# Performance work log

Hardware: AMD Instinct MI355X
Metric: run time of the kernel (lower is better)

## Reference

```python
"""Hybrid bidirectional encoder trunk: DEPTH post-norm (DeepNorm) layers.

Each layer:
  token-mixing sublayer (parallel branches on the same normalised residual h):
    one combined input projection h @ w_in -> [q | k | v | pool-in | gate_A | gate_B]
    branch A: 2-D neighbourhood attention over the (ROWS x GRID_W) token grid,
              window min(8,ROWS) x 16 clamped at borders, learned per-head 2-D relative bias
    branch B: multi-scale centred mean pooling (windows 2/4/8/16 per channel group,
              cumulative-sum form) minus identity, per-group linear map, per-channel scale
    each branch projected to D_MODEL, merged by per-channel sigmoid gates from h,
    one output projection; h <- LN(alpha*h + out)
  channel-mixing sublayer: gated MLP with centred depthwise conv (width 3) before GELU,
    plus per-layer input embedding p[i] projected to D_MODEL and gated by sigmoid(h W);
    h <- LN(alpha*h + ffn + ple)
Inputs: x (BATCH, SEQ, D_MODEL), p (DEPTH, BATCH, SEQ, 256), stacked per-layer weights.
Output: (BATCH, SEQ, D_MODEL).
"""
import jax, jax.numpy as jnp
from jax import lax
import numpy as np

D_MODEL = 1024
BATCH = 8
SEQ = 2048
DEPTH = 4

GRID_W = 64
N_HEADS = 8
HEAD_DIM = 64
D_ATTN = N_HEADS * HEAD_DIM
KH_MAX = 8
KW = 16
Q_BLOCK = KW
K_BLOCK = 2 * KW
POOL_WINDOWS = (2, 4, 8, 16)
POOL_GROUPS = len(POOL_WINDOWS)
D_POOL = 512
POOL_GROUP_DIM = D_POOL // POOL_GROUPS
D_FF = 2816
CONV_W = 3
PLE_DIM = 256
N_PROJ = 3 * D_ATTN + D_POOL + 2 * D_MODEL
ALPHA = (2 * DEPTH) ** 0.25
BETA = (8 * DEPTH) ** -0.25
LN_EPS = 1e-5
NEG_INF = -1e30


def layer_norm(x, g, b):
    xf = x.astype(jnp.float32)
    mu = jnp.mean(xf, axis=-1, keepdims=True)
    xc = xf - mu
    var = jnp.mean(xc * xc, axis=-1, keepdims=True)
    y = xc * lax.rsqrt(var + LN_EPS)
    return (y * g.astype(jnp.float32) + b.astype(jnp.float32)).astype(x.dtype)


def neighbourhood_attention(q, k, v, rpb):
    b, s, _ = q.shape
    rows = s // GRID_W
    kh = min(KH_MAX, rows)

    def to_grid(t):
        return t.reshape(b, rows, GRID_W, N_HEADS, HEAD_DIM).transpose(0, 3, 1, 2, 4)

    q, k, v = to_grid(q), to_grid(k), to_grid(v)
    r = np.arange(rows)
    row_start = np.clip(r - kh // 2, 0, rows - kh)
    row_idx = row_start[:, None] + np.arange(kh)
    k_rows = k[:, :, row_idx]
    v_rows = v[:, :, row_idx]
    row_off = row_idx - r[:, None] + KH_MAX - 1
    scale = HEAD_DIM ** -0.5
    outs = []
    for c0q in range(0, GRID_W, Q_BLOCK):
        c0k = int(np.clip(c0q - KW // 2, 0, GRID_W - K_BLOCK))
        qc = c0q + np.arange(Q_BLOCK)
        kc = c0k + np.arange(K_BLOCK)
        col_start = np.clip(qc - KW // 2, 0, GRID_W - KW)
        valid = (kc[None, :] >= col_start[:, None]) & (kc[None, :] < col_start[:, None] + KW)
        col_off = np.clip(kc[None, :] - qc[:, None], -(KW - 1), KW - 1) + KW - 1
        bias = rpb[:, row_off[:, None, :, None], col_off[None, :, None, :]]
        qb = q[:, :, :, c0q:c0q + Q_BLOCK]
        kb = k_rows[:, :, :, :, c0k:c0k + K_BLOCK]
        vb = v_rows[:, :, :, :, c0k:c0k + K_BLOCK]
        sc = jnp.einsum('bhrqd,bhrikd->bhrqik', qb, kb).astype(jnp.float32) * scale + bias.astype(jnp.float32)
        sc = jnp.where(valid[:, None, :], sc, NEG_INF)
        pr = jax.nn.softmax(sc.reshape(b, N_HEADS, rows, Q_BLOCK, kh * K_BLOCK), axis=-1)
        pr = pr.reshape(sc.shape).astype(v.dtype)
        outs.append(jnp.einsum('bhrqik,bhrikd->bhrqd', pr, vb))
    o = jnp.concatenate(outs, axis=3)
    return o.transpose(0, 2, 3, 1, 4).reshape(b, s, D_ATTN)


def multiscale_pool(u):
    b, s, _ = u.shape
    uf = u.astype(jnp.float32)
    cs = jnp.concatenate([jnp.zeros((b, 1, D_POOL), jnp.float32), jnp.cumsum(uf, axis=1)], axis=1)
    t = np.arange(s)
    outs = []
    for g, w in enumerate(POOL_WINDOWS):
        lo = np.clip(t - w // 2, 0, s)
        hi = np.clip(t + w // 2, 0, s)
        cnt = (hi - lo).astype(np.float32)
        sl = slice(g * POOL_GROUP_DIM, (g + 1) * POOL_GROUP_DIM)
        csg = cs[:, :, sl]
        mean = (csg[:, hi] - csg[:, lo]) / cnt[None, :, None]
        outs.append(mean - uf[:, :, sl])
    return jnp.concatenate(outs, axis=-1).astype(u.dtype)


def dwconv_centred(h, w, bias):
    s = h.shape[1]
    pad = CONV_W // 2
    hp = jnp.pad(h, ((0, 0), (pad, CONV_W - 1 - pad), (0, 0)))
    y = hp[:, 0:s] * w[0]
    for j in range(1, CONV_W):
        y = y + hp[:, j:j + s] * w[j]
    return y + bias


def setup_inputs(seed: int = 0) -> dict:
    key = jax.random.key(seed)
    ks = jax.random.split(key, 24)
    f32 = jnp.float32
    nrm = lambda k, shape, sc: jax.random.normal(k, shape, f32) * sc
    L, D = DEPTH, D_MODEL
    w_in = jnp.concatenate([
        nrm(ks[0], (L, D, D_ATTN), D ** -0.5),
        nrm(ks[1], (L, D, D_ATTN), D ** -0.5),
        nrm(ks[2], (L, D, D_ATTN), D ** -0.5 * BETA),
        nrm(ks[3], (L, D, D_POOL), D ** -0.5),
        nrm(ks[4], (L, D, 2 * D), D ** -0.5),
    ], axis=-1)
    return {
        "x": jax.random.normal(ks[5], (BATCH, SEQ, D), f32),
        "p": jax.random.normal(ks[6], (DEPTH, BATCH, SEQ, PLE_DIM), f32),
        "ln_in_g": 1.0 + nrm(ks[7], (D,), 0.02),
        "ln_in_b": nrm(ks[8], (D,), 0.02),
        "w_in": w_in,
        "b_in": nrm(ks[9], (L, N_PROJ), 0.01),
        "rpb": nrm(ks[10], (L, N_HEADS, 2 * KH_MAX - 1, 2 * KW - 1), 0.02),
        "w_attn_out": nrm(ks[11], (L, D_ATTN, D), D_ATTN ** -0.5 * BETA),
        "pool_w": nrm(ks[12], (L, POOL_GROUPS, POOL_GROUP_DIM, POOL_GROUP_DIM), POOL_GROUP_DIM ** -0.5),
        "pool_scale": 1.0 + nrm(ks[13], (L, D_POOL), 0.02),
        "w_pool_out": nrm(ks[14], (L, D_POOL, D), D_POOL ** -0.5 * BETA),
        "w_mix_out": nrm(ks[15], (L, D, D), D ** -0.5 * BETA),
        "ln1_g": 1.0 + nrm(ks[16], (L, D), 0.02),
        "ln1_b": nrm(ks[17], (L, D), 0.02),
        "w_up": nrm(ks[18], (L, D, 2 * D_FF), D ** -0.5),
        "conv_w": nrm(ks[19], (L, CONV_W, D_FF), CONV_W ** -0.5),
        "conv_b": nrm(ks[20], (L, D_FF), 0.01),
        "w_down": nrm(ks[21], (L, D_FF, D), D_FF ** -0.5 * BETA),
        "w_ple_gate": nrm(ks[22], (L, D, D), D ** -0.5),
        "w_ple_proj": nrm(ks[23], (L, PLE_DIM, D), PLE_DIM ** -0.5 * BETA),
        "ln2_g": 1.0 + nrm(jax.random.fold_in(key, 100), (L, D), 0.02),
        "ln2_b": nrm(jax.random.fold_in(key, 101), (L, D), 0.02),
    }


def reference(x, p, ln_in_g, ln_in_b, w_in, b_in, rpb, w_attn_out, pool_w, pool_scale,
              w_pool_out, w_mix_out, ln1_g, ln1_b, w_up, conv_w, conv_b, w_down,
              w_ple_gate, w_ple_proj, ln2_g, ln2_b):
    b, s, _ = x.shape
    splits = [D_ATTN, 2 * D_ATTN, 3 * D_ATTN, 3 * D_ATTN + D_POOL, 3 * D_ATTN + D_POOL + D_MODEL]
    h = layer_norm(x, ln_in_g, ln_in_b)
    for i in range(DEPTH):
        proj = h @ w_in[i] + b_in[i]
        q, k, v, u_pool, g_a, g_b = jnp.split(proj, splits, axis=-1)
        y_attn = neighbourhood_attention(q, k, v, rpb[i]) @ w_attn_out[i]
        pooled = multiscale_pool(u_pool).reshape(b, s, POOL_GROUPS, POOL_GROUP_DIM)
        pooled = jnp.einsum('bsgc,gcd->bsgd', pooled, pool_w[i]).reshape(b, s, D_POOL) * pool_scale[i]
        y_pool = pooled @ w_pool_out[i]
        merged = jax.nn.sigmoid(g_a) * y_attn + jax.nn.sigmoid(g_b) * y_pool
        h = layer_norm(ALPHA * h + merged @ w_mix_out[i], ln1_g[i], ln1_b[i])
        h_val, h_gate = jnp.split(h @ w_up[i], 2, axis=-1)
        act = jax.nn.gelu(dwconv_centred(h_gate, conv_w[i], conv_b[i]), approximate=False)
        ffn = (act * h_val) @ w_down[i]
        ple = jax.nn.sigmoid(h @ w_ple_gate[i]) * (p[i] @ w_ple_proj[i])
        h = layer_norm(ALPHA * h + ffn + ple, ln2_g[i], ln2_b[i])
    return h
```

## Files before the change

### kernel.hip

```cpp
#include <hip/hip_runtime.h>
#include <cstdio>
#include <cstdint>

#define LAS __attribute__((address_space(3)))
typedef _Float16 f16;
typedef _Float16 f16x8 __attribute__((ext_vector_type(8)));
typedef _Float16 f16x4 __attribute__((ext_vector_type(4)));
typedef _Float16 f16x2 __attribute__((ext_vector_type(2)));
typedef float f32x4 __attribute__((ext_vector_type(4)));
typedef float f32x2 __attribute__((ext_vector_type(2)));
typedef unsigned u32x4 __attribute__((ext_vector_type(4)));
typedef unsigned u32x2 __attribute__((ext_vector_type(2)));

constexpr int DM = 1024, NB = 8, SEQ = 2048, M = NB * SEQ, DEPTH = 4, NH = 8, HD = 64, DA = 512, DP = 512, DFF = 2816, PLE = 256, NPROJ = 4096;
constexpr int GW = 64, ROWS = SEQ / GW;
constexpr float ALPHA = 1.681792830507429f;
constexpr float LN_EPS = 1e-5f;
constexpr int NWAVES = 8, NTHREADS = 512;

constexpr size_t MiB = 1u << 20;
constexpr size_t WS_CTL = 0, CTL_ZERO_BYTES = 1 * MiB;
constexpr size_t WS_W = 4 * MiB;
constexpr size_t W_IN = WS_W, W_A = WS_W + 8 * MiB, W_PC = WS_W + 9 * MiB, W_MIX = WS_W + 10 * MiB, W_UP = WS_W + 12 * MiB, W_D = WS_W + 23 * MiB, W_G = WS_W + 29 * MiB, W_P = WS_W + 31 * MiB;
constexpr size_t WS_H16 = 36 * MiB, WS_P16 = 68 * MiB, WS_PLE = 76 * MiB, WS_BIG = 108 * MiB;
constexpr size_t B_Q = WS_BIG, B_K = WS_BIG + 16 * MiB, B_U = WS_BIG + 32 * MiB, B_VT = WS_BIG + 48 * MiB, B_SG = WS_BIG + 64 * MiB, B_ATT = WS_BIG + 128 * MiB, B_PD = WS_BIG + 144 * MiB, B_MRG = WS_BIG + 160 * MiB;
constexpr size_t B_VAL = WS_BIG, B_GATE = WS_BIG + 88 * MiB;
constexpr size_t WS_END = 300 * MiB;
constexpr int CW_BAR = 4096;

constexpr int RING_BYTES = 131072, LDSCTL_OFF = RING_BYTES, MISC_OFF = LDSCTL_OFF + 320, LDS_BYTES = 147456;

#define VM_WAIT() asm volatile("s_waitcnt vmcnt(0)" ::: "memory")
#define LDS_WAIT() asm volatile("s_waitcnt lgkmcnt(0)" ::: "memory")

#define XB_TMO      128
#define XB_XCNT(j)  (256  + 64 * (j))
#define XB_XSUB(j)  (1280 + 64 * (j))
#define XB_XGEN(j)  (2304 + 64 * (j))
#define XB_TOP      3328
#define XB_TOPGEN   3392
#define XCD_BAR_WORDS 3456
#define XB_SPIN_CAP (1u << 20)
__device__ __forceinline__ unsigned xb_ld(unsigned* p)              { return __hip_atomic_load(p, __ATOMIC_RELAXED, __HIP_MEMORY_SCOPE_AGENT); }
__device__ __forceinline__ unsigned xb_add(unsigned* p, unsigned v) { return __hip_atomic_fetch_add(p, v, __ATOMIC_RELAXED, __HIP_MEMORY_SCOPE_AGENT); }
__device__ __forceinline__ unsigned xb_xcc_id() { return (unsigned)__builtin_amdgcn_s_getreg((3 << 11) | 20) & 0xFu; }
#define XB_SPIN(cond, bar) do { unsigned _sp = 0; while (cond) { __builtin_amdgcn_s_sleep(1); \
    if ((++_sp & 255u) == 0u) { if (xb_ld(&(bar)[XB_TMO])) break; if (_sp > XB_SPIN_CAP) { atomicAdd(&(bar)[XB_TMO], 1u); break; } } } } while (0)
struct XcdBarrier { unsigned* bar; unsigned x; volatile LAS unsigned* st; };
__device__ __forceinline__ XcdBarrier xcd_barrier_post(unsigned* bar, volatile LAS unsigned* st) {
    XcdBarrier b; b.bar = bar; b.x = xb_xcc_id(); b.st = st;
    if (threadIdx.x == 0) (void)xb_add(&bar[XB_XCNT(b.x)], 1u);
    return b;
}
__device__ __forceinline__ void xcd_barrier_complete(unsigned* bar, unsigned x, unsigned& nloc, unsigned& nx) {
    const unsigned G = gridDim.x * gridDim.y * gridDim.z;
    unsigned sum, cnt, mine, sp = 0u;
    for (;;) {
        sum = 0u; cnt = 0u; mine = 0u;
#pragma unroll
        for (unsigned j = 0; j < 16; ++j) { const unsigned c = xb_ld(&bar[XB_XCNT(j)]); sum += c; cnt += (c > 0u) ? 1u : 0u; mine = (j == x) ? c : mine; }
        if (sum == G) break;
        __builtin_amdgcn_s_sleep(1);
        if ((++sp & 255u) == 0u) { if (xb_ld(&bar[XB_TMO])) break; if (sp > XB_SPIN_CAP) { atomicAdd(&bar[XB_TMO], 1u); break; } }
    }
    nloc = mine > 0u ? mine : 1u; nx = cnt > 0u ? cnt : 1u;
}
__device__ __forceinline__ void xcd_barrier(const XcdBarrier& b) {
    asm volatile("s_waitcnt vmcnt(0)" ::: "memory");
    __syncthreads();
    if (threadIdx.x == 0) {
        unsigned* bar = b.bar;
        __builtin_amdgcn_s_waitcnt(0);
        unsigned nloc = b.st[0], nx = b.st[1];
        if (nloc == 0u) { xcd_barrier_complete(bar, b.x, nloc, nx); b.st[0] = nloc; b.st[1] = nx; }
        const unsigned old = xb_add(&bar[XB_XSUB(b.x)], 1u);
        const unsigned gen = old / nloc;
        if (old + 1u == (gen + 1u) * nloc) {
            __builtin_amdgcn_fence(__ATOMIC_RELEASE, "agent");
            asm volatile("s_waitcnt vmcnt(0)" ::: "memory");
            const unsigned og = xb_add(&bar[XB_TOP], 1u);
            const unsigned tg = og / nx;
            if (og + 1u == (tg + 1u) * nx) xb_add(&bar[XB_TOPGEN], 1u);
            else XB_SPIN(xb_ld(&bar[XB_TOPGEN]) == tg, bar);
            __builtin_amdgcn_fence(__ATOMIC_ACQUIRE, "agent");
            xb_add(&bar[XB_XGEN(b.x)], 1u);
            asm volatile("s_waitcnt vmcnt(0)" ::: "memory");
        } else {
            XB_SPIN(xb_ld(&bar[XB_XGEN(b.x)]) == gen, bar);
            __builtin_amdgcn_fence(__ATOMIC_ACQUIRE, "agent");
            asm volatile("s_waitcnt vmcnt(0)" ::: "memory");
        }
    }
    __syncthreads();
}

namespace pg8 {
constexpr int BM = 256, BK = 64, HALF = 128, HTB = HALF * BK * 2, NXCD = 8, WGM = 8;
__host__ __device__ __forceinline__ int lds_byte(int r, int c) { const int st = (r >> 4) * 2 + (c >> 5), rr = r & 15, cc = c & 31, ob = rr * 64 + cc * 2; return st * 1024 + (ob ^ (((ob >> 9) & 1) << 5)); }
__host__ __device__ __forceinline__ void stage_rc(int b, int& R, int& C) { const int st = b / 1024, sb = b % 1024, swz = sb ^ (((sb >> 9) & 1) << 5); R = (st >> 1) * 16 + swz / 64; C = (st & 1) * 32 + (swz % 64) / 2; }
__host__ __device__ __forceinline__ int perm32(int rho) { const int n = rho >> 4, i = rho & 15; return 8 * (i >> 2) + 4 * n + (i & 3); }

__device__ __forceinline__ void tile_order(int nM, int nN, int L, int& pm, int& pn) {
    const int nwg = nM * nN; int wgid = L;
    { const int q = nwg / NXCD, r = nwg % NXCD, xcd = wgid % NXCD, off = wgid / NXCD; wgid = (xcd < r ? xcd * (q + 1) : r * (q + 1) + (xcd - r) * q) + off; }
    const int nig = WGM * nN, gid = wgid / nig, fm = gid * WGM, gsz = (nM - fm) < WGM ? (nM - fm) : WGM;
    pm = fm + ((wgid % nig) % gsz); pn = (wgid % nig) / gsz;
}

struct GUnit { const char* A; const char* B; int K; int kind; int pm; int pn; };

template <class Sched, class Epi>
__device__ __forceinline__ void gemm_phase(LAS unsigned char* lds, const Sched& S, const Epi& E) {
    const int tid = threadIdx.x, wid = __builtin_amdgcn_readfirstlane(tid >> 6), lane = tid & 63, wr = wid >> 2, wc = wid & 3, fr = lane & 15, fq = lane >> 4;
    int R0, C0; stage_rc(tid * 16, R0, C0);
    const unsigned ra = (unsigned)R0, rb = (unsigned)((R0 & ~31) + perm32(R0 & 31)), c2 = (unsigned)C0 * 2u;
    const size_t kstep = (size_t)(BK * 2);
    const unsigned ldsw = (unsigned)wid * 1024u;
    const int aoff = lds_byte(wr * 64 + fr, fq * 8), boff = lds_byte(wc * 32 + fr, fq * 8);
#define PG8_SA(b, h) (((b) * 2 + (h)) * HTB)
#define PG8_SB(b, h) ((4 + (b) * 2 + (h)) * HTB)
#define PG8_STAGE(bufoff, gbase, voff, h64) do { \
        __builtin_amdgcn_global_load_lds((const unsigned*)((const char*)(gbase) + (voff)), (LAS unsigned*)(lds + (bufoff) + ldsw), 16, 0, 0); \
        __builtin_amdgcn_global_load_lds((const unsigned*)((const char*)(gbase) + (h64) + (voff)), (LAS unsigned*)(lds + (bufoff) + ldsw + 8192), 16, 0, 0); } while (0)
#define PG8_LDA(dst, b, h) do { _Pragma("unroll") for (int m = 0; m < 4; ++m) _Pragma("unroll") for (int k = 0; k < 2; ++k) dst[m][k] = *(const LAS f16x8*)(lds + PG8_SA(b, h) + aoff + m * 2048 + k * 1024); } while (0)
#define PG8_LDB(dst, b, h) do { _Pragma("unroll") for (int n = 0; n < 2; ++n) _Pragma("unroll") for (int k = 0; k < 2; ++k) dst[n][k] = *(const LAS f16x8*)(lds + PG8_SB(b, h) + boff + n * 2048 + k * 1024); } while (0)
#define PG8_MMA(ai, bj, At, Bt) do { __builtin_amdgcn_s_setprio(1); _Pragma("unroll") for (int m = 0; m < 4; ++m) _Pragma("unroll") for (int n = 0; n < 2; ++n) _Pragma("unroll") for (int k = 0; k < 2; ++k) \
        acc[ai][bj][m][n] = __builtin_amdgcn_mfma_f32_16x16x32_f16(Bt[n][k], At[m][k], acc[ai][bj][m][n], 0, 0, 0); __builtin_amdgcn_s_setprio(0); } while (0)
#define PG8_WAIT_V(n) asm volatile("s_waitcnt vmcnt(" #n ")" ::: "memory")
#define PG8_WAIT_L(n) asm volatile("s_waitcnt lgkmcnt(" #n ")" ::: "memory")
#define PG8_BAR __builtin_amdgcn_s_barrier()
#define PG8_SCHED __builtin_amdgcn_sched_barrier(0)
    GUnit cur, nxt; int ui = 0;
    if (!S.next(0, cur)) return;
    f32x4 acc[2][2][4][2];
#pragma unroll
    for (int a = 0; a < 2; ++a)
#pragma unroll
        for (int b = 0; b < 2; ++b)
#pragma unroll
            for (int m = 0; m < 4; ++m)
#pragma unroll
                for (int n = 0; n < 2; ++n) acc[a][b][m][n] = (f32x4){0.f, 0.f, 0.f, 0.f};
    f16x8 At[4][2], B0[2][2], B1[2][2];
    const char* cA = cur.A; const char* cB = cur.B;
    unsigned cK2 = (unsigned)cur.K * 2u;
    unsigned cvA = ra * cK2 + c2, cvB = rb * cK2 + c2;
    size_t ch64 = (size_t)64 * cK2, chs = (size_t)128 * cK2;
    PG8_STAGE(PG8_SB(0, 0), cB, cvB, ch64); PG8_STAGE(PG8_SB(0, 1), cB + chs, cvB, ch64); PG8_STAGE(PG8_SA(0, 0), cA, cvA, ch64); PG8_STAGE(PG8_SA(0, 1), cA + chs, cvA, ch64);
    if (wr == 1) PG8_BAR;
    PG8_WAIT_V(2); PG8_BAR;
    PG8_STAGE(PG8_SB(1, 0), cB + kstep, cvB, ch64); PG8_STAGE(PG8_SA(1, 0), cA + kstep, cvA, ch64); PG8_STAGE(PG8_SB(1, 1), cB + chs + kstep, cvB, ch64);
    PG8_WAIT_V(6); PG8_BAR;
    for (;;) {
        const bool has_next = S.next(ui + 1, nxt);
        const char* nA = has_next ? nxt.A : cA; const char* nB = has_next ? nxt.B : cB;
        const unsigned nK2 = has_next ? (unsigned)nxt.K * 2u : cK2;
        const unsigned nvA = ra * nK2 + c2, nvB = rb * nK2 + c2;
        const size_t nh64 = (size_t)64 * nK2, nhs = (size_t)128 * nK2;
        const int nt = (int)(cK2 >> 7);
        for (int t = 0; t < nt; t += 2) {
            const bool last = (t == nt - 2);
            const char* a1 = cA + (size_t)(t + 1) * kstep;
            const char* a2 = last ? nA : cA + (size_t)(t + 2) * kstep; const char* b2 = last ? nB : cB + (size_t)(t + 2) * kstep;
            const char* a3 = a2 + kstep; const char* b3 = b2 + kstep;
            const unsigned vA2 = last ? nvA : cvA, vB2 = last ? nvB : cvB;
            const size_t h2 = last ? nh64 : ch64, hs2 = last ? nhs : chs;
            PG8_LDB(B0, 0, 0); PG8_LDB(B1, 0, 1); PG8_SCHED; PG8_LDA(At, 0, 0); PG8_STAGE(PG8_SA(1, 1), a1 + chs, cvA, ch64);
            PG8_WAIT_V(8); PG8_WAIT_L(0); PG8_BAR; PG8_MMA(0, 0, At, B0); PG8_MMA(0, 1, At, B1); PG8_BAR; PG8_SCHED;
            PG8_LDA(At, 0, 1); PG8_STAGE(PG8_SB(0, 0), b2, vB2, h2); PG8_STAGE(PG8_SB(0, 1), b2 + hs2, vB2, h2); PG8_STAGE(PG8_SA(0, 0), a2, vA2, h2);
            PG8_WAIT_V(8); PG8_WAIT_L(0); PG8_BAR; PG8_MMA(1, 0, At, B0); PG8_MMA(1, 1, At, B1); PG8_BAR; PG8_SCHED;
            PG8_LDB(B0, 1, 0); PG8_LDB(B1, 1, 1); PG8_SCHED; PG8_LDA(At, 1, 0); PG8_STAGE(PG8_SA(0, 1), a2 + hs2, vA2, h2);
            PG8_WAIT_V(8); PG8_WAIT_L(0); PG8_BAR; PG8_MMA(0, 0, At, B0); PG8_MMA(0, 1, At, B1); PG8_BAR; PG8_SCHED;
            PG8_LDA(At, 1, 1); PG8_STAGE(PG8_SB(1, 0), b3, vB2, h2); PG8_STAGE(PG8_SB(1, 1), b3 + hs2, vB2, h2); PG8_STAGE(PG8_SA(1, 0), a3, vA2, h2);
            PG8_WAIT_V(8); PG8_WAIT_L(0); PG8_BAR; PG8_MMA(1, 0, At, B0); PG8_MMA(1, 1, At, B1); PG8_BAR; PG8_SCHED;
        }
        if (wr == 0) PG8_BAR;
        E(acc, cur, wr, wc, fr, fq);
        if (!has_next) break;
#pragma unroll
        for (int a = 0; a < 2; ++a)
#pragma unroll
            for (int b = 0; b < 2; ++b)
#pragma unroll
                for (int m = 0; m < 4; ++m)
#pragma unroll
                    for (int n = 0; n < 2; ++n) acc[a][b][m][n] = (f32x4){0.f, 0.f, 0.f, 0.f};
        cur = nxt; cA = nA; cB = nB; cK2 = nK2; cvA = nvA; cvB = nvB; ch64 = nh64; chs = nhs; ++ui;
        if (wr == 1) PG8_BAR;
    }
    PG8_WAIT_V(0);
    PG8_BAR;
#undef PG8_SA
#undef PG8_SB
#undef PG8_STAGE
#undef PG8_LDA
#undef PG8_LDB
#undef PG8_MMA
#undef PG8_WAIT_V
#undef PG8_WAIT_L
#undef PG8_BAR
#undef PG8_SCHED
}
}
using pg8::GUnit;

enum Kind { K_Q = 0, K_K, K_U, K_SG, K_VT, K_Y1, K_Y2, K_MIX, K_VAL, K_GATE, K_PP, K_PG, K_DOWN };

__device__ __forceinline__ unsigned pk_f16(float lo, float hi) { f16x2 h = {(f16)lo, (f16)hi}; return __builtin_bit_cast(unsigned, h); }
__device__ __forceinline__ u32x4 pk8(const f32x4 v0, const f32x4 v1) { u32x4 w; w.x = pk_f16(v0[0], v0[1]); w.y = pk_f16(v0[2], v0[3]); w.z = pk_f16(v1[0], v1[1]); w.w = pk_f16(v1[2], v1[3]); return w; }
__device__ __forceinline__ void unpk8(const u32x4 w, f32x4& v0, f32x4& v1) {
    const f16x8 h = __builtin_bit_cast(f16x8, w);
    v0 = (f32x4){(float)h[0], (float)h[1], (float)h[2], (float)h[3]}; v1 = (f32x4){(float)h[4], (float)h[5], (float)h[6], (float)h[7]};
}
__device__ __forceinline__ float sigmoidf_(float x) { return __builtin_amdgcn_rcpf(1.0f + __expf(-x)); }
__device__ __forceinline__ f32x4 sig4(const f32x4 v) { return (f32x4){sigmoidf_(v[0]), sigmoidf_(v[1]), sigmoidf_(v[2]), sigmoidf_(v[3])}; }

struct Epi {
    unsigned char* ws; float* out; const float* b_in;
    __device__ __forceinline__ void operator()(const f32x4 (&acc)[2][2][4][2], const GUnit& u, int wr, int wc, int fr, int fq) const {
        const int kind = u.kind;
        const int rl0 = wr * 64 + fr, cl0 = wc * 32 + 8 * fq;
        const int grow0 = u.pm * 256 + rl0, gcol0 = u.pn * 256 + cl0;
        if (kind <= K_SG) {
            f16* base; int ldc, col0; const float* bias = b_in + gcol0;
            if (kind == K_Q)      { base = (f16*)(ws + B_Q); ldc = 512; col0 = gcol0; }
            else if (kind == K_K) { base = (f16*)(ws + B_K); ldc = 512; col0 = gcol0 - 512; }
            else if (kind == K_U) { base = (f16*)(ws + B_U); ldc = 512; col0 = gcol0 - 1536; }
            else                  { base = (f16*)(ws + B_SG); ldc = 2048; col0 = gcol0 - 2048; }
            f32x4 bv[2][2];
#pragma unroll
            for (int bj = 0; bj < 2; ++bj)
#pragma unroll
                for (int n = 0; n < 2; ++n) bv[bj][n] = *(const f32x4*)(bias + bj * 128 + 4 * n);
#pragma unroll
            for (int ai = 0; ai < 2; ++ai)
#pragma unroll
                for (int m = 0; m < 4; ++m) { f16* rowp = base + (size_t)(grow0 + ai * 128 + m * 16) * ldc + col0;
#pragma unroll
                    for (int bj = 0; bj < 2; ++bj) { f32x4 v0 = acc[ai][bj][m][0] + bv[bj][0], v1 = acc[ai][bj][m][1] + bv[bj][1];
                        if (kind == K_SG) { v0 = sig4(v0); v1 = sig4(v1); }
                        *(u32x4*)(rowp + bj * 128) = pk8(v0, v1); } }
        } else if (kind == K_VT) {
            f16* base = (f16*)(ws + B_VT);
#pragma unroll
            for (int ai = 0; ai < 2; ++ai)
#pragma unroll
                for (int m = 0; m < 4; ++m) { const int row = grow0 + ai * 128 + m * 16; const float bz = b_in[1024 + row]; f16* rowp = base + (size_t)row * M + gcol0;
#pragma unroll
                    for (int bj = 0; bj < 2; ++bj) *(u32x4*)(rowp + bj * 128) = pk8(acc[ai][bj][m][0] + bz, acc[ai][bj][m][1] + bz); }
        } else if (kind == K_Y1 || kind == K_Y2) {
            f16* mrg = (f16*)(ws + B_MRG); const f16* sg = (const f16*)(ws + B_SG) + (kind == K_Y2 ? 1024 : 0);
#pragma unroll
            for (int ai = 0; ai < 2; ++ai)
#pragma unroll
                for (int m = 0; m < 4; ++m) { const size_t row = (size_t)(grow0 + ai * 128 + m * 16);
#pragma unroll
                    for (int bj = 0; bj < 2; ++bj) { const int col = gcol0 + bj * 128;
                        f32x4 g0, g1; unpk8(*(const u32x4*)(sg + row * 2048 + col), g0, g1);
                        f32x4 v0 = acc[ai][bj][m][0] * g0, v1 = acc[ai][bj][m][1] * g1;
                        if (kind == K_Y2) { f32x4 p0, p1; unpk8(*(const u32x4*)(mrg + row * 1024 + col), p0, p1); v0 += p0; v1 += p1; }
                        *(u32x4*)(mrg + row * 1024 + col) = pk8(v0, v1); } }
        } else if (kind == K_MIX || kind == K_DOWN) {
            const f16* ple = (const f16*)(ws + WS_PLE);
#pragma unroll
            for (int ai = 0; ai < 2; ++ai)
#pragma unroll
                for (int m = 0; m < 4; ++m) { const size_t row = (size_t)(grow0 + ai * 128 + m * 16);
#pragma unroll
                    for (int bj = 0; bj < 2; ++bj) { const int col = gcol0 + bj * 128; float* o = out + row * 1024 + col;
                        f32x4 v0 = acc[ai][bj][m][0] + ALPHA * *(const f32x4*)o, v1 = acc[ai][bj][m][1] + ALPHA * *(const f32x4*)(o + 4);
                        if (kind == K_DOWN) { f32x4 p0, p1; unpk8(*(const u32x4*)(ple + row * 1024 + col), p0, p1); v0 += p0; v1 += p1; }
                        *(f32x4*)o = v0; *(f32x4*)(o + 4) = v1; } }
        } else if (kind == K_VAL || kind == K_GATE) {
            f16* base = (f16*)(ws + (kind == K_VAL ? B_VAL : B_GATE)); const int col0 = gcol0 - (kind == K_GATE ? DFF : 0);
#pragma unroll
            for (int ai = 0; ai < 2; ++ai)
#pragma unroll
                for (int m = 0; m < 4; ++m) { f16* rowp = base + (size_t)(grow0 + ai * 128 + m * 16) * DFF + col0;
#pragma unroll
                    for (int bj = 0; bj < 2; ++bj) *(u32x4*)(rowp + bj * 128) = pk8(acc[ai][bj][m][0], acc[ai][bj][m][1]); }
        } else {
            f16* ple = (f16*)(ws + WS_PLE);
#pragma unroll
            for (int ai = 0; ai < 2; ++ai)
#pragma unroll
                for (int m = 0; m < 4; ++m) { f16* rowp = ple + (size_t)(grow0 + ai * 128 + m * 16) * 1024 + gcol0;
#pragma unroll
                    for (int bj = 0; bj < 2; ++bj) { f32x4 v0 = acc[ai][bj][m][0], v1 = acc[ai][bj][m][1];
                        if (kind == K_PG) { f32x4 p0, p1; unpk8(*(const u32x4*)(rowp + bj * 128), p0, p1); v0 = sig4(v0) * p0; v1 = sig4(v1) * p1; }
                        *(u32x4*)(rowp + bj * 128) = pk8(v0, v1); } }
        }
    }
};

enum Phase { PH_A = 0, PH_C, PH_D, PH_E, PH_F };
struct Sched {
    int phase, c, G; unsigned char* ws;
    __device__ __forceinline__ bool next(int i, GUnit& u) const {
        const char* w = (const char*)ws;
        if (phase == PH_A) {
            const int L = i * G + c; if (L >= 1024) return false;
            if (L < 896) { int pm, j; pg8::tile_order(64, 14, L, pm, j); const int pn = j < 4 ? j : j + 2;
                u.A = w + WS_H16 + (size_t)pm * 256 * 1024 * 2; u.B = w + W_IN + (size_t)pn * 256 * 1024 * 2; u.K = 1024; u.pm = pm; u.pn = pn;
                u.kind = pn < 2 ? K_Q : (pn < 4 ? K_K : (pn < 8 ? K_U : K_SG)); }
            else { int pm, pn; pg8::tile_order(2, 64, L - 896, pm, pn);
                u.A = w + W_IN + (size_t)(1024 + pm * 256) * 1024 * 2; u.B = w + WS_H16 + (size_t)pn * 256 * 1024 * 2; u.K = 1024; u.pm = pm; u.pn = pn; u.kind = K_VT; }
            return true;
        } else if (phase == PH_C) {
            if (i >= 2 || c >= 256) return false;
            int pm, pn; pg8::tile_order(64, 4, c, pm, pn); u.pm = pm; u.pn = pn; u.K = 512;
            if (i == 0) { u.A = w + B_ATT + (size_t)pm * 256 * 512 * 2; u.B = w + W_A + (size_t)pn * 256 * 512 * 2; u.kind = K_Y1; }
            else        { u.A = w + B_PD + (size_t)pm * 256 * 512 * 2; u.B = w + W_PC + (size_t)pn * 256 * 512 * 2; u.kind = K_Y2; }
            return true;
        } else if (phase == PH_D) {
            if (i >= 1 || c >= 256) return false;
            int pm, pn; pg8::tile_order(64, 4, c, pm, pn); u.pm = pm; u.pn = pn; u.K = 1024;
            u.A = w + B_MRG + (size_t)pm * 256 * 1024 * 2; u.B = w + W_MIX + (size_t)pn * 256 * 1024 * 2; u.kind = K_MIX; return true;
        } else if (phase == PH_E) {
            if (i < 2) { if (c >= 256) return false; int pm, pn; pg8::tile_order(64, 4, c, pm, pn); u.pm = pm; u.pn = pn;
                if (i == 0) { u.K = 256; u.A = w + WS_P16 + (size_t)pm * 256 * 256 * 2; u.B = w + W_P + (size_t)pn * 256 * 256 * 2; u.kind = K_PP; }
                else        { u.K = 1024; u.A = w + WS_H16 + (size_t)pm * 256 * 1024 * 2; u.B = w + W_G + (size_t)pn * 256 * 1024 * 2; u.kind = K_PG; }
                return true; }
            const int L = (i - 2) * G + c; if (L >= 1408) return false;
            int pm, pn; pg8::tile_order(64, 22, L, pm, pn); u.pm = pm; u.pn = pn; u.K = 1024;
            u.A = w + WS_H16 + (size_t)pm * 256 * 1024 * 2; u.B = w + W_UP + (size_t)pn * 256 * 1024 * 2; u.kind = pn < 11 ? K_VAL : K_GATE; return true;
        } else {
            if (i >= 1 || c >= 256) return false;
            int pm, pn; pg8::tile_order(64, 4, c, pm, pn); u.pm = pm; u.pn = pn; u.K = DFF;
            u.A = w + B_VAL + (size_t)pm * 256 * DFF * 2; u.B = w + W_D + (size_t)pn * 256 * DFF * 2; u.kind = K_DOWN; return true;
        }
    }
};

__device__ __forceinline__ float wave_sum(float v) {
#pragma unroll
    for (int o = 1; o < 64; o <<= 1) v += __shfl_xor(v, o);
    return v;
}
__device__ __forceinline__ void transpose_item(const float* W, int ldw, int K, int nblk, f16* WT, LAS float* scr, int item, int lane) {
    const int kb = item / nblk, nb = item % nblk, k0 = 64 * kb, n0 = 32 * nb;
#pragma unroll 8
    for (int i = 0; i < 32; ++i) { const int kk = 2 * i + (lane >> 5); scr[kk * 33 + (lane & 31)] = W[(size_t)(k0 + kk) * ldw + n0 + (lane & 31)]; }
    LDS_WAIT(); asm volatile("" ::: "memory");
    const int c = lane & 7;
#pragma unroll
    for (int j = 0; j < 4; ++j) { const int n = (lane >> 3) + 8 * j; const LAS float* s = scr + (8 * c) * 33 + n;
        u32x4 o; o.x = pk_f16(s[0 * 33], s[1 * 33]); o.y = pk_f16(s[2 * 33], s[3 * 33]); o.z = pk_f16(s[4 * 33], s[5 * 33]); o.w = pk_f16(s[6 * 33], s[7 * 33]);
        *(u32x4*)(WT + (size_t)(n0 + n) * K + k0 + 8 * c) = o; }
    LDS_WAIT(); asm volatile("" ::: "memory");
}
__device__ __forceinline__ void ln_row(const float* xrow, const float* g, const float* b, float* orow, f16* hrow, int lane) {
    const f32x4* xr = (const f32x4*)xrow + lane;
    f32x4 v[4]; float s = 0.f;
#pragma unroll
    for (int j = 0; j < 4; ++j) { v[j] = xr[64 * j]; s += (v[j].x + v[j].y) + (v[j].z + v[j].w); }
    const float mean = wave_sum(s) * (1.f / DM); float s2 = 0.f;
#pragma unroll
    for (int j = 0; j < 4; ++j) { v[j] = v[j] - mean; s2 += (v[j].x * v[j].x + v[j].y * v[j].y) + (v[j].z * v[j].z + v[j].w * v[j].w); }
    const float rstd = 1.f / sqrtf(wave_sum(s2) * (1.f / DM) + LN_EPS);
#pragma unroll
    for (int j = 0; j < 4; ++j) { const f32x4 gg = ((const f32x4*)g)[lane + 64 * j], bb = ((const f32x4*)b)[lane + 64 * j]; const f32x4 y = v[j] * rstd * gg + bb;
        ((f32x4*)orow)[lane + 64 * j] = y; u32x2 w; w.x = pk_f16(y.x, y.y); w.y = pk_f16(y.z, y.w); ((u32x2*)hrow)[lane + 64 * j] = w; }
}

__device__ __forceinline__ void attn_wave_unit(const f16* __restrict__ Q, const f16* __restrict__ Kb, const f16* __restrict__ VT, f16* __restrict__ ATT, const LAS float* bias, int b, int r, int h, int qb, int lane) {
    const int i = lane & 15, g = lane >> 4;
    const int c0q = qb * 16, c0k = min(max(c0q - 8, 0), 32), rs = min(max(r - 4, 0), ROWS - 8);
    const int qc = c0q + i, cs = min(max(qc - 8, 0), GW - 16);
    const f16* qp = Q + (size_t)(b * SEQ + r * GW + qc) * DA + h * HD + 8 * g;
    const f16x8 qf0 = *(const f16x8*)qp, qf1 = *(const f16x8*)(qp + 32);
    f32x4 st[8][2];
#pragma unroll
    for (int kr = 0; kr < 8; ++kr) {
        const f16* kp = Kb + (size_t)(b * SEQ + (rs + kr) * GW + c0k + i) * DA + h * HD + 8 * g;
#pragma unroll
        for (int ct = 0; ct < 2; ++ct) {
            const f16x8 k0 = *(const f16x8*)(kp + ct * 16 * DA), k1 = *(const f16x8*)(kp + ct * 16 * DA + 32);
            f32x4 a = (f32x4){0.f, 0.f, 0.f, 0.f};
            a = __builtin_amdgcn_mfma_f32_16x16x32_f16(k0, qf0, a, 0, 0, 0);
            a = __builtin_amdgcn_mfma_f32_16x16x32_f16(k1, qf1, a, 0, 0, 0);
            st[kr][ct] = a;
        }
    }
    float mx = -1e30f;
#pragma unroll
    for (int kr = 0; kr < 8; ++kr) {
        const LAS float* brow = bias + (h * 15 + (rs + kr - r + 7)) * 31;
#pragma unroll
        for (int ct = 0; ct < 2; ++ct)
#pragma unroll
            for (int e = 0; e < 4; ++e) {
                const int kc = c0k + 16 * ct + 4 * g + e; const bool valid = (kc >= cs) && (kc < cs + 16);
                const int co = min(max(kc - qc + 15, 0), 30);
                float s = st[kr][ct][e] * 0.125f + brow[co];
                s = valid ? s : -1e30f; st[kr][ct][e] = s; mx = fmaxf(mx, s);
            }
    }
    mx = fmaxf(mx, __shfl_xor(mx, 16)); mx = fmaxf(mx, __shfl_xor(mx, 32));
    float sum = 0.f;
#pragma unroll
    for (int kr = 0; kr < 8; ++kr)
#pragma unroll
        for (int ct = 0; ct < 2; ++ct)
#pragma unroll
            for (int e = 0; e < 4; ++e) { const float p = __expf(st[kr][ct][e] - mx); st[kr][ct][e] = p; sum += p; }
    sum += __shfl_xor(sum, 16); sum += __shfl_xor(sum, 32);
    f32x4 o[4];
#pragma unroll
    for (int dt = 0; dt < 4; ++dt) o[dt] = (f32x4){0.f, 0.f, 0.f, 0.f};
#pragma unroll
    for (int kr = 0; kr < 8; ++kr) {
        f16x8 pf;
#pragma unroll
        for (int e = 0; e < 4; ++e) { pf[e] = (f16)st[kr][0][e]; pf[4 + e] = (f16)st[kr][1][e]; }
#pragma unroll
        for (int dt = 0; dt < 4; ++dt) {
            const f16* vp = VT + (size_t)(h * HD + 16 * dt + i) * M + b * SEQ + (rs + kr) * GW + c0k + 4 * g;
            const f16x4 v0 = *(const f16x4*)vp, v1 = *(const f16x4*)(vp + 16);
            f16x8 vf;
#pragma unroll
            for (int e = 0; e < 4; ++e) { vf[e] = v0[e]; vf[4 + e] = v1[e]; }
            o[dt] = __builtin_amdgcn_mfma_f32_16x16x32_f16(vf, pf, o[dt], 0, 0, 0);
        }
    }
    const float inv = 1.0f / sum;
    f16* op = ATT + (size_t)(b * SEQ + r * GW + qc) * DA + h * HD + 4 * g;
#pragma unroll
    for (int dt = 0; dt < 4; ++dt) { u32x2 w; w.x = pk_f16(o[dt][0] * inv, o[dt][1] * inv); w.y = pk_f16(o[dt][2] * inv, o[dt][3] * inv); *(u32x2*)(op + 16 * dt) = w; }
}

struct Args { const float* in[22]; float* out; unsigned char* ws; };

__global__ void __launch_bounds__(NTHREADS, 2) mk_fwd(Args args) {
    extern __shared__ __attribute__((aligned(16))) unsigned char lds_raw[];
    LAS unsigned char* lds = (LAS unsigned char*)lds_raw;
    volatile LAS unsigned* MISC = (volatile LAS unsigned*)(lds + MISC_OFF);
    const int tid0 = threadIdx.x, lane0 = tid0 & 63, wave = __builtin_amdgcn_readfirstlane(tid0 >> 6);
    const int G = gridDim.x, bx = blockIdx.x;
    const int vcu = (G % 8 == 0) ? (bx % 8) * (G / 8) + bx / 8 : bx;
    const int gw = vcu * NWAVES + wave, NGW = G * NWAVES;
    const int gt0 = vcu * NTHREADS + tid0, NGT = G * NTHREADS;
    unsigned char* ws = args.ws; float* out = args.out;
    for (int u = tid0; u < (LDS_BYTES - LDSCTL_OFF) / 4; u += NTHREADS) ((LAS unsigned*)(lds + LDSCTL_OFF))[u] = 0u;
    __syncthreads();
    XcdBarrier bar = xcd_barrier_post((unsigned*)(ws + WS_CTL) + CW_BAR, MISC + 8);
#define GRID_BAR() xcd_barrier(bar)

    f16* H16 = (f16*)(ws + WS_H16);
    constexpr int NSTEPS = 1 + 10 * DEPTH;
    for (int step = 0; step < NSTEPS; ++step) {
        const int layer = step == 0 ? 0 : (step - 1) / 10, st = step == 0 ? -1 : (step - 1) % 10;
        int lane = lane0, tid = tid0, gt = gt0; asm volatile("" : "+v"(lane), "+v"(tid), "+v"(gt));
        if (st == 1 || st == 3 || st == 4 || st == 6 || st == 8) {
            const int ph = st == 1 ? PH_A : (st == 3 ? PH_C : (st == 4 ? PH_D : (st == 6 ? PH_E : PH_F)));
            const Epi E{ws, out, args.in[5] + (size_t)layer * NPROJ};
            const Sched S{ph, bx, G, ws};
            pg8::gemm_phase(lds, S, E);
        } else if (st == -1 || st == 5 || st == 9) {
            const float* src = st == -1 ? args.in[0] : out;
            const float* g = st == -1 ? args.in[2] : (st == 5 ? args.in[12] : args.in[20]) + (size_t)layer * DM;
            const float* b = st == -1 ? args.in[3] : (st == 5 ? args.in[13] : args.in[21]) + (size_t)layer * DM;
            for (int m = gw; m < M; m += NGW) ln_row(src + (size_t)m * DM, g, b, out + (size_t)m * DM, H16 + (size_t)m * DM, lane);
        } else if (st == 0) {
            LAS float* scr = (LAS float*)(lds + wave * 16384);
            constexpr int I_IN = 16 * 128, I_A = 8 * 32, I_MIX = 16 * 32, I_UP = 16 * 176, I_D = 44 * 32, I_G = 16 * 32, I_P = 4 * 32;
            constexpr int NITEMS = I_IN + I_A + I_MIX + I_UP + I_D + I_G + I_P;
            for (int it = gw; it < NITEMS; it += NGW) {
                int r = it;
                if (r < I_IN) { transpose_item(args.in[4] + (size_t)layer * DM * NPROJ, NPROJ, DM, 128, (f16*)(ws + W_IN), scr, r, lane); continue; } r -= I_IN;
                if (r < I_A) { transpose_item(args.in[7] + (size_t)layer * DA * DM, DM, DA, 32, (f16*)(ws + W_A), scr, r, lane); continue; } r -= I_A;
                if (r < I_MIX) { transpose_item(args.in[11] + (size_t)layer * DM * DM, DM, DM, 32, (f16*)(ws + W_MIX), scr, r, lane); continue; } r -= I_MIX;
                if (r < I_UP) { transpose_item(args.in[14] + (size_t)layer * DM * 2 * DFF, 2 * DFF, DM, 176, (f16*)(ws + W_UP), scr, r, lane); continue; } r -= I_UP;
                if (r < I_D) { transpose_item(args.in[17] + (size_t)layer * DFF * DM, DM, DFF, 32, (f16*)(ws + W_D), scr, r, lane); continue; } r -= I_D;
                if (r < I_G) { transpose_item(args.in[18] + (size_t)layer * DM * DM, DM, DM, 32, (f16*)(ws + W_G), scr, r, lane); continue; } r -= I_G;
                transpose_item(args.in[19] + (size_t)layer * PLE * DM, DM, PLE, 32, (f16*)(ws + W_P), scr, r, lane);
            }
            const float* pw = args.in[8] + (size_t)layer * 4 * 128 * 128; const float* psc = args.in[9] + (size_t)layer * DP; const float* wpo = args.in[10] + (size_t)layer * DP * DM;
            for (int it = gw; it < 64 * 16; it += NGW) {
                const int kb = it >> 4, nb = it & 15, k0 = kb * 8, g = k0 >> 7, c0 = k0 & 127, n = nb * 64 + lane;
                float a8[8];
#pragma unroll
                for (int j = 0; j < 8; ++j) a8[j] = 0.f;
                for (int d = 0; d < 128; ++d) { const float wv = wpo[(size_t)(g * 128 + d) * DM + n] * psc[g * 128 + d];
#pragma unroll
                    for (int j = 0; j < 8; ++j) a8[j] += pw[(size_t)(g * 128 + c0 + j) * 128 + d] * wv; }
                u32x4 o; o.x = pk_f16(a8[0], a8[1]); o.y = pk_f16(a8[2], a8[3]); o.z = pk_f16(a8[4], a8[5]); o.w = pk_f16(a8[6], a8[7]);
                *(u32x4*)((f16*)(ws + W_PC) + (size_t)n * DP + k0) = o;
            }
            const float* pl = args.in[1] + (size_t)layer * M * PLE; f16* P16 = (f16*)(ws + WS_P16);
            for (size_t e = (size_t)gt; e < (size_t)M * PLE / 8; e += NGT) { const f32x4 a = ((const f32x4*)pl)[2 * e], b = ((const f32x4*)pl)[2 * e + 1]; ((u32x4*)P16)[e] = pk8(a, b); }
        } else if (st == 2) {
            LAS float* bias = (LAS float*)lds;
            const float* rp = args.in[6] + (size_t)layer * NH * 15 * 31;
            for (int e = tid; e < NH * 15 * 31; e += NTHREADS) bias[e] = rp[e];
            __syncthreads();
            const f16* Q = (const f16*)(ws + B_Q); const f16* Kb = (const f16*)(ws + B_K); const f16* VT = (const f16*)(ws + B_VT); f16* ATT = (f16*)(ws + B_ATT);
            for (int bu = vcu; bu < NB * ROWS * 4; bu += G) {
                const int b = bu >> 7, r = (bu & 127) >> 2, hp = bu & 3;
                attn_wave_unit(Q, Kb, VT, ATT, bias, b, r, hp * 2 + (wave >> 2), wave & 3, lane);
            }
            const f16* U = (const f16*)(ws + B_U); f16* PD = (f16*)(ws + B_PD);
            for (int it = gt; it < M * 64; it += NGT) {
                const int t = it >> 6, ch = it & 63, grp = ch >> 4, half = 1 << grp, s = t & (SEQ - 1);
                const int lo = max(s - half, 0), hi = min(s + half, SEQ);
                float a8[8];
#pragma unroll
                for (int j = 0; j < 8; ++j) a8[j] = 0.f;
                const f16* up = U + (size_t)(t - s) * DP + ch * 8;
                for (int s2 = lo; s2 < hi; ++s2) { const f16x8 v = *(const f16x8*)(up + (size_t)s2 * DP);
#pragma unroll
                    for (int j = 0; j < 8; ++j) a8[j] += (float)v[j]; }
                const f16x8 self = *(const f16x8*)(up + (size_t)s * DP); const float rc = 1.0f / (float)(hi - lo);
                u32x4 o; o.x = pk_f16(a8[0] * rc - (float)self[0], a8[1] * rc - (float)self[1]); o.y = pk_f16(a8[2] * rc - (float)self[2], a8[3] * rc - (float)self[3]);
                o.z = pk_f16(a8[4] * rc - (float)self[4], a8[5] * rc - (float)self[5]); o.w = pk_f16(a8[6] * rc - (float)self[6], a8[7] * rc - (float)self[7]);
                *(u32x4*)(PD + (size_t)t * DP + ch * 8) = o;
            }
            __syncthreads();
        } else {
            f16* VAL = (f16*)(ws + B_VAL); const f16* GATE = (const f16*)(ws + B_GATE);
            const float* cw = args.in[15] + (size_t)layer * 3 * DFF; const float* cb = args.in[16] + (size_t)layer * DFF;
            constexpr int NCH = DFF / 8;
            for (int it = gt; it < M * NCH; it += NGT) {
                const int t = it / NCH, fc = it - t * NCH, f0 = fc * 8, s = t & (SEQ - 1);
                const f16* gp = GATE + (size_t)t * DFF + f0;
                const f16x8 g1 = *(const f16x8*)gp; f16x8 g0, g2;
#pragma unroll
                for (int j = 0; j < 8; ++j) { g0[j] = (f16)0.f; g2[j] = (f16)0.f; }
                if (s > 0) g0 = *(const f16x8*)(gp - DFF);
                if (s < SEQ - 1) g2 = *(const f16x8*)(gp + DFF);
                const f16x8 vv = *(const f16x8*)(VAL + (size_t)t * DFF + f0);
                float r8[8];
#pragma unroll
                for (int j = 0; j < 8; ++j) { const float y = (float)g0[j] * cw[f0 + j] + (float)g1[j] * cw[DFF + f0 + j] + (float)g2[j] * cw[2 * DFF + f0 + j] + cb[f0 + j];
                    r8[j] = 0.5f * y * (1.0f + erff(y * 0.70710678118654752f)) * (float)vv[j]; }
                u32x4 o; o.x = pk_f16(r8[0], r8[1]); o.y = pk_f16(r8[2], r8[3]); o.z = pk_f16(r8[4], r8[5]); o.w = pk_f16(r8[6], r8[7]);
                *(u32x4*)(VAL + (size_t)t * DFF + f0) = o;
            }
        }
        if (step + 1 < NSTEPS) GRID_BAR();
    }
}

extern "C" void kernel_launch(void* const* d_in, const int* in_sizes, int n_in, void* d_out, int out_size, void* d_ws, size_t ws_size, hipStream_t stream) {
    static int grid = 0;
    if (grid == 0) {
        if (n_in != 22 || out_size != M * DM || ws_size < WS_END) { fprintf(stderr, "kernel_launch: unexpected problem (n_in %d, out %d, ws %zu)\n", n_in, out_size, ws_size); grid = -1; return; }
        { const int exp_sizes[22] = {M * DM, DEPTH * M * PLE, DM, DM, DEPTH * DM * NPROJ, DEPTH * NPROJ, DEPTH * NH * 15 * 31, DEPTH * DA * DM, DEPTH * 4 * 128 * 128, DEPTH * DP, DEPTH * DP * DM, DEPTH * DM * DM,
              DEPTH * DM, DEPTH * DM, DEPTH * DM * 2 * DFF, DEPTH * 3 * DFF, DEPTH * DFF, DEPTH * DFF * DM, DEPTH * DM * DM, DEPTH * PLE * DM, DEPTH * DM, DEPTH * DM};
          for (int i = 0; i < 22; ++i) if (in_sizes[i] != exp_sizes[i]) { fprintf(stderr, "kernel_launch: input %d has %d elements, expected %d\n", i, in_sizes[i], exp_sizes[i]); grid = -1; return; } }
        int dev = 0, cus = 0;
        if (hipGetDevice(&dev) != hipSuccess || hipDeviceGetAttribute(&cus, hipDeviceAttributeMultiprocessorCount, dev) != hipSuccess) { grid = -1; return; }
        if (hipFuncSetAttribute((const void*)mk_fwd, hipFuncAttributeMaxDynamicSharedMemorySize, LDS_BYTES) != hipSuccess) { fprintf(stderr, "kernel_launch: hipFuncSetAttribute failed\n"); grid = -1; return; }
        int per_cu = 0;
        if (hipOccupancyMaxActiveBlocksPerMultiprocessor(&per_cu, (const void*)mk_fwd, NTHREADS, LDS_BYTES) != hipSuccess || per_cu < 1) fprintf(stderr, "kernel_launch: occupancy query reports %d\n", per_cu);
        (void)hipGetLastError();
        grid = cus;
    }
    if (grid < 0) return;
    if (hipMemsetAsync((char*)d_ws + WS_CTL, 0, CTL_ZERO_BYTES, stream) != hipSuccess) return;
    Args a{};
    for (int i = 0; i < 22; ++i) a.in[i] = (const float*)d_in[i];
    a.out = (float*)d_out; a.ws = (unsigned char*)d_ws;
    hipLaunchKernelGGL(mk_fwd, dim3(grid), dim3(NTHREADS), LDS_BYTES, stream, a);
}
```

Before: 4.877 ms.

## Stream conv+GELU over token segments with polynomial erf; stage residual in separate buffer

The depthwise conv plus GELU step now walks 16-token segments per channel chunk. It loads the conv weights once and reuses neighbouring gate rows through a sliding window instead of reloading three rows per token. Exact erff is replaced by an Abramowitz–Stegun style polynomial with exp2, evaluated on packed float pairs, which trades a little accuracy for fewer instructions. Residual sums from the MIX/DOWN epilogues go to a new workspace buffer that the layer norm then reads, rather than being written in place over the output. A REPEAT_ST debug macro is also added; it is off by default.

```diff
diff --git a/kernel.hip b/kernel.hip
--- a/kernel.hip
+++ b/kernel.hip
@@ -25,7 +25,8 @@
 constexpr size_t WS_H16 = 36 * MiB, WS_P16 = 68 * MiB, WS_PLE = 76 * MiB, WS_BIG = 108 * MiB;
 constexpr size_t B_Q = WS_BIG, B_K = WS_BIG + 16 * MiB, B_U = WS_BIG + 32 * MiB, B_VT = WS_BIG + 48 * MiB, B_SG = WS_BIG + 64 * MiB, B_ATT = WS_BIG + 128 * MiB, B_PD = WS_BIG + 144 * MiB, B_MRG = WS_BIG + 160 * MiB;
 constexpr size_t B_VAL = WS_BIG, B_GATE = WS_BIG + 88 * MiB;
-constexpr size_t WS_END = 300 * MiB;
+constexpr size_t WS_Z = 300 * MiB;
+constexpr size_t WS_END = 364 * MiB;
 constexpr int CW_BAR = 4096;
 
 constexpr int RING_BYTES = 131072, LDSCTL_OFF = RING_BYTES, MISC_OFF = LDSCTL_OFF + 320, LDS_BYTES = 147456;
@@ -212,6 +213,15 @@
     const f16x8 h = __builtin_bit_cast(f16x8, w);
     v0 = (f32x4){(float)h[0], (float)h[1], (float)h[2], (float)h[3]}; v1 = (f32x4){(float)h[4], (float)h[5], (float)h[6], (float)h[7]};
 }
+__device__ __forceinline__ f32x2 gelu_pk(f32x2 v) {
+    const f32x2 av = __builtin_elementwise_abs(v), d = av * 0.2316418882f + 1.0f;
+    f32x2 t; t.x = __builtin_amdgcn_rcpf(d.x); t.y = __builtin_amdgcn_rcpf(d.y);
+    f32x2 q = t * 0.5307027145f + (-0.7265760135f); q = q * t + 0.7107068705f; q = q * t + (-0.142248368f); q = q * t + 0.127414796f; q = q * t;
+    const f32x2 s = (v * v) * (-0.72134752044f);
+    f32x2 e; e.x = __builtin_amdgcn_exp2f(s.x); e.y = __builtin_amdgcn_exp2f(s.y);
+    const f32x2 m = v * (q * e), r = v - m;
+    f32x2 o; o.x = v.x < 0.f ? m.x : r.x; o.y = v.y < 0.f ? m.y : r.y; return o;
+}
 __device__ __forceinline__ float sigmoidf_(float x) { return __builtin_amdgcn_rcpf(1.0f + __expf(-x)); }
 __device__ __forceinline__ f32x4 sig4(const f32x4 v) { return (f32x4){sigmoidf_(v[0]), sigmoidf_(v[1]), sigmoidf_(v[2]), sigmoidf_(v[3])}; }
 
@@ -267,8 +277,8 @@
 #pragma unroll
                 for (int m = 0; m < 4; ++m) { const size_t row = (size_t)(grow0 + ai * 128 + m * 16);
 #pragma unroll
-                    for (int bj = 0; bj < 2; ++bj) { const int col = gcol0 + bj * 128; float* o = out + row * 1024 + col;
-                        f32x4 v0 = acc[ai][bj][m][0] + ALPHA * *(const f32x4*)o, v1 = acc[ai][bj][m][1] + ALPHA * *(const f32x4*)(o + 4);
+                    for (int bj = 0; bj < 2; ++bj) { const int col = gcol0 + bj * 128; const float* hi = out + row * 1024 + col; float* o = (float*)(ws + WS_Z) + row * 1024 + col;
+                        f32x4 v0 = acc[ai][bj][m][0] + ALPHA * *(const f32x4*)hi, v1 = acc[ai][bj][m][1] + ALPHA * *(const f32x4*)(hi + 4);
                         if (kind == K_DOWN) { f32x4 p0, p1; unpk8(*(const u32x4*)(ple + row * 1024 + col), p0, p1); v0 += p0; v1 += p1; }
                         *(f32x4*)o = v0; *(f32x4*)(o + 4) = v1; } }
         } else if (kind == K_VAL || kind == K_GATE) {
@@ -447,9 +457,13 @@
 #define GRID_BAR() xcd_barrier(bar)
 
     f16* H16 = (f16*)(ws + WS_H16);
-    constexpr int NSTEPS = 1 + 10 * DEPTH;
+#ifndef REPEAT_ST
+#define REPEAT_ST -1
+#endif
+    constexpr int SPL = 10 + (REPEAT_ST >= 0 ? 1 : 0);
+    constexpr int NSTEPS = 1 + SPL * DEPTH;
     for (int step = 0; step < NSTEPS; ++step) {
-        const int layer = step == 0 ? 0 : (step - 1) / 10, st = step == 0 ? -1 : (step - 1) % 10;
+        const int layer = step == 0 ? 0 : (step - 1) / SPL, sidx = step == 0 ? -1 : (step - 1) % SPL, st = (REPEAT_ST >= 0 && sidx > REPEAT_ST) ? sidx - 1 : sidx;
         int lane = lane0, tid = tid0, gt = gt0; asm volatile("" : "+v"(lane), "+v"(tid), "+v"(gt));
         if (st == 1 || st == 3 || st == 4 || st == 6 || st == 8) {
             const int ph = st == 1 ? PH_A : (st == 3 ? PH_C : (st == 4 ? PH_D : (st == 6 ? PH_E : PH_F)));
@@ -457,7 +471,7 @@
             const Sched S{ph, bx, G, ws};
             pg8::gemm_phase(lds, S, E);
         } else if (st == -1 || st == 5 || st == 9) {
-            const float* src = st == -1 ? args.in[0] : out;
+            const float* src = st == -1 ? args.in[0] : (const float*)(ws + WS_Z);
             const float* g = st == -1 ? args.in[2] : (st == 5 ? args.in[12] : args.in[20]) + (size_t)layer * DM;
             const float* b = st == -1 ? args.in[3] : (st == 5 ? args.in[13] : args.in[21]) + (size_t)layer * DM;
             for (int m = gw; m < M; m += NGW) ln_row(src + (size_t)m * DM, g, b, out + (size_t)m * DM, H16 + (size_t)m * DM, lane);
@@ -519,22 +533,36 @@
         } else {
             f16* VAL = (f16*)(ws + B_VAL); const f16* GATE = (const f16*)(ws + B_GATE);
             const float* cw = args.in[15] + (size_t)layer * 3 * DFF; const float* cb = args.in[16] + (size_t)layer * DFF;
-            constexpr int NCH = DFF / 8;
-            for (int it = gt; it < M * NCH; it += NGT) {
-                const int t = it / NCH, fc = it - t * NCH, f0 = fc * 8, s = t & (SEQ - 1);
-                const f16* gp = GATE + (size_t)t * DFF + f0;
-                const f16x8 g1 = *(const f16x8*)gp; f16x8 g0, g2;
-#pragma unroll
-                for (int j = 0; j < 8; ++j) { g0[j] = (f16)0.f; g2[j] = (f16)0.f; }
-                if (s > 0) g0 = *(const f16x8*)(gp - DFF);
-                if (s < SEQ - 1) g2 = *(const f16x8*)(gp + DFF);
-                const f16x8 vv = *(const f16x8*)(VAL + (size_t)t * DFF + f0);
-                float r8[8];
-#pragma unroll
-                for (int j = 0; j < 8; ++j) { const float y = (float)g0[j] * cw[f0 + j] + (float)g1[j] * cw[DFF + f0 + j] + (float)g2[j] * cw[2 * DFF + f0 + j] + cb[f0 + j];
-                    r8[j] = 0.5f * y * (1.0f + erff(y * 0.70710678118654752f)) * (float)vv[j]; }
-                u32x4 o; o.x = pk_f16(r8[0], r8[1]); o.y = pk_f16(r8[2], r8[3]); o.z = pk_f16(r8[4], r8[5]); o.w = pk_f16(r8[6], r8[7]);
-                *(u32x4*)(VAL + (size_t)t * DFF + f0) = o;
+            constexpr int NCH = DFF / 8, TS = 16, NSEG = M / TS;
+            for (int it = gt; it < NSEG * NCH; it += NGT) {
+                const int seg = it / NCH, fc = it - seg * NCH, f0 = fc * 8, t0 = seg * TS, s0 = t0 & (SEQ - 1);
+                f32x2 w0[4], w1[4], w2[4], bb[4];
+#pragma unroll
+                for (int j = 0; j < 4; ++j) { w0[j] = *(const f32x2*)(cw + f0 + 2 * j); w1[j] = *(const f32x2*)(cw + DFF + f0 + 2 * j); w2[j] = *(const f32x2*)(cw + 2 * DFF + f0 + 2 * j); bb[j] = *(const f32x2*)(cb + f0 + 2 * j); }
+                const f16* gp = GATE + (size_t)t0 * DFF + f0; f16* vp = VAL + (size_t)t0 * DFF + f0;
+                f16x8 gprev, gcur = *(const f16x8*)gp;
+#pragma unroll
+                for (int j = 0; j < 8; ++j) gprev[j] = (f16)0.f;
+                if (s0 > 0) gprev = *(const f16x8*)(gp - DFF);
+#pragma unroll 4
+                for (int j = 0; j < TS; ++j) {
+                    f16x8 gnext;
+#pragma unroll
+                    for (int q = 0; q < 8; ++q) gnext[q] = (f16)0.f;
+                    if (s0 + j < SEQ - 1) gnext = *(const f16x8*)(gp + (size_t)(j + 1) * DFF);
+                    const f16x8 vv = *(const f16x8*)(vp + (size_t)j * DFF);
+                    unsigned ow[4];
+#pragma unroll
+                    for (int q = 0; q < 4; ++q) {
+                        const f32x2 a = {(float)gprev[2 * q], (float)gprev[2 * q + 1]}, b = {(float)gcur[2 * q], (float)gcur[2 * q + 1]}, c = {(float)gnext[2 * q], (float)gnext[2 * q + 1]};
+                        const f32x2 y = a * w0[q] + b * w1[q] + c * w2[q] + bb[q];
+                        const f32x2 g = gelu_pk(y);
+                        ow[q] = pk_f16(g.x * (float)vv[2 * q], g.y * (float)vv[2 * q + 1]);
+                    }
+                    u32x4 o; o.x = ow[0]; o.y = ow[1]; o.z = ow[2]; o.w = ow[3];
+                    *(u32x4*)(vp + (size_t)j * DFF) = o;
+                    gprev = gcur; gcur = gnext;
+                }
             }
         }
         if (step + 1 < NSTEPS) GRID_BAR();
```

After: 3.949 ms. 1.23x faster.
